# Performance work log

Measured on AMD Instinct MI355X. Metric: run time of the kernel, lower is better.

Reference implementation:

```python
"""Hybrid decoder trunk: DEPTH post-norm (DeepNorm) layers, each with parallel head groups
(differential attention + short gated convolution) behind one combined input projection and
one output projection, followed by a PEER product-key expert-retrieval channel mixer.
16 learned meta tokens are prepended before layer 0 and dropped at the end.

Inputs: x (BATCH, SEQ, D_MODEL) float32 plus all learned parameters (see setup_inputs).
Output: (BATCH, SEQ, D_MODEL).
"""
import math
import jax, jax.numpy as jnp
from jax import lax

D_MODEL = 1024
BATCH = 32
SEQ = 2048
DEPTH = 4

N_META = 16
ATTN_HEADS = 4
ATTN_DK = 64
ATTN_DV = 2 * ATTN_DK
ATTN_WIDTH = ATTN_HEADS * ATTN_DV
CONV_WIDTH = D_MODEL - ATTN_WIDTH
CONV_K = 3
MIX_WIDTH = ATTN_WIDTH + CONV_WIDTH
Q_COLS = ATTN_HEADS * 2 * ATTN_DK
K_COLS = Q_COLS
V_COLS = ATTN_WIDTH
IN_COLS = Q_COLS + K_COLS + V_COLS + 3 * CONV_WIDTH
Q_BLOCK = 128
REL_BUCKETS = 32
REL_MAX_DIST = 128
PEER_HEADS = 8
PEER_NKEYS = 128
PEER_N = PEER_NKEYS * PEER_NKEYS
PEER_DQ = 256
PEER_TOPK = 16
PEER_CHUNK = 256
DEEPNORM_ALPHA = (2 * DEPTH) ** 0.25
DEEPNORM_BETA = (8 * DEPTH) ** -0.25
LN_EPS = 1e-5
RMS_EPS = 1e-5
NEG_BIG = -1e30


def layer_norm(x, g, b):
    xf = x.astype(jnp.float32)
    mu = xf.mean(-1, keepdims=True)
    var = jnp.square(xf - mu).mean(-1, keepdims=True)
    return ((xf - mu) * lax.rsqrt(var + LN_EPS) * g.astype(jnp.float32) + b.astype(jnp.float32)).astype(x.dtype)


def t5_bucket(qpos, kpos):
    """Causal T5 bucket of distance max(q-k,0): 16 exact buckets, 16 log-spaced up to 128."""
    n = jnp.maximum(qpos[:, None] - kpos[None, :], 0)
    max_exact = REL_BUCKETS // 2
    nf = jnp.maximum(n, 1).astype(jnp.float32)
    large = max_exact + (jnp.log(nf / max_exact) / math.log(REL_MAX_DIST / max_exact)
                         * (REL_BUCKETS - max_exact)).astype(jnp.int32)
    large = jnp.minimum(large, REL_BUCKETS - 1)
    return jnp.where(n < max_exact, n, large)


def diff_attn_block(qb, qpos, k, v, kpos, rel_bias, lam):
    """qb (B,Q,H,2,DK); k (B,K,H,2,DK); v (B,K,H,DV) -> (B,Q,H,DV) float32."""
    logits = jnp.einsum('bqhmd,bkhmd->bhmqk', qb.astype(jnp.float32), k.astype(jnp.float32)) * (ATTN_DK ** -0.5)
    bias = rel_bias.astype(jnp.float32)[t5_bucket(qpos, kpos)]
    bias = jnp.transpose(bias, (2, 0, 1))[None, :, None]
    mask = kpos[None, :] <= qpos[:, None]
    logits = jnp.where(mask, logits + bias, NEG_BIG)
    p = jax.nn.softmax(logits, axis=-1)
    attn = p[:, :, 0] - lam * p[:, :, 1]
    return jnp.einsum('bhqk,bkhd->bqhd', attn, v.astype(jnp.float32))


def differential_attention(q, k, v, rel_bias, lam, subln_g, lam_init):
    """q,k (B,L,H,2,DK), v (B,L,H,DV); L = N_META + SEQ. Causal, swept in query blocks."""
    Bn, L = q.shape[0], q.shape[1]
    kpos = jnp.arange(L, dtype=jnp.int32)
    mpos = jnp.arange(N_META, dtype=jnp.int32)
    out_meta = diff_attn_block(q[:, :N_META], mpos, k[:, :N_META], v[:, :N_META], mpos, rel_bias, lam)
    n_blk = (L - N_META) // Q_BLOCK
    q_real = q[:, N_META:].reshape(Bn, n_blk, Q_BLOCK, ATTN_HEADS, 2, ATTN_DK)
    q_real = jnp.moveaxis(q_real, 1, 0)

    def one_block(args):
        qb, bi = args
        qpos = N_META + bi * Q_BLOCK + jnp.arange(Q_BLOCK, dtype=jnp.int32)
        return diff_attn_block(qb, qpos, k, v, kpos, rel_bias, lam)

    out_real = lax.map(one_block, (q_real, jnp.arange(n_blk, dtype=jnp.int32)))
    out_real = jnp.moveaxis(out_real, 0, 1).reshape(Bn, L - N_META, ATTN_HEADS, ATTN_DV)
    out = jnp.concatenate([out_meta, out_real], axis=1)
    out = out * lax.rsqrt(jnp.square(out).mean(-1, keepdims=True) + RMS_EPS)
    out = out * subln_g.astype(jnp.float32) * (1.0 - lam_init)
    return out.reshape(Bn, L, ATTN_WIDTH).astype(q.dtype)


def short_conv(z, w):
    """Causal depthwise width-3 convolution over positions. z (B,L,C), w (CONV_K,C)."""
    return lax.conv_general_dilated(z, w[:, None, :].astype(z.dtype), window_strides=(1,),
                                    padding=[(CONV_K - 1, 0)],
                                    dimension_numbers=('NWC', 'WIO', 'NWC'),
                                    feature_group_count=CONV_WIDTH)


def peer(x, w_q, sub_keys, u, v):
    """PEER: 8 heads, product keys (2 x 128 sub-keys), top-16 single-neuron experts per head."""
    Bn, L, _ = x.shape
    T = Bn * L
    n_chunks = -(-T // PEER_CHUNK)
    pad = n_chunks * PEER_CHUNK - T
    xt = jnp.pad(x.reshape(T, D_MODEL), ((0, pad), (0, 0))).reshape(n_chunks, PEER_CHUNK, D_MODEL)

    def one_chunk(xc):
        q = (xc @ w_q).reshape(PEER_CHUNK, PEER_HEADS, 2, PEER_DQ // 2)
        s = jnp.einsum('thpd,hpnd->thpn', q.astype(jnp.float32), sub_keys.astype(jnp.float32))
        s1, i1 = lax.top_k(s[:, :, 0], PEER_TOPK)
        s2, i2 = lax.top_k(s[:, :, 1], PEER_TOPK)
        cand = (s1[..., :, None] + s2[..., None, :]).reshape(PEER_CHUNK, PEER_HEADS, PEER_TOPK * PEER_TOPK)
        sc, ci = lax.top_k(cand, PEER_TOPK)
        idx = (jnp.take_along_axis(i1, ci // PEER_TOPK, axis=-1) * PEER_NKEYS
               + jnp.take_along_axis(i2, ci % PEER_TOPK, axis=-1))
        g = jax.nn.softmax(sc, axis=-1)
        ue = u[idx]
        ve = v[idx]
        act = jax.nn.gelu(jnp.einsum('td,thkd->thk', xc, ue), approximate=False)
        return jnp.einsum('thk,thkd->td', (g * act).astype(xc.dtype), ve)

    out = lax.map(one_chunk, xt)
    return out.reshape(n_chunks * PEER_CHUNK, D_MODEL)[:T].reshape(Bn, L, D_MODEL)


def setup_inputs(seed: int = 0) -> dict:
    key = jax.random.key(seed)
    ks = jax.random.split(key, 24)
    f32 = jnp.float32
    nrm = lambda k, shape, s: jax.random.normal(k, shape, f32) * s
    col_scale = jnp.concatenate([
        jnp.ones((Q_COLS + K_COLS,), f32), jnp.full((V_COLS,), DEEPNORM_BETA, f32),
        jnp.ones((2 * CONV_WIDTH,), f32), jnp.full((CONV_WIDTH,), DEEPNORM_BETA, f32)])
    return {
        "x": nrm(ks[0], (BATCH, SEQ, D_MODEL), 1.0),
        "meta_tokens": nrm(ks[1], (N_META, D_MODEL), 1.0),
        "ln_in_g": 1.0 + nrm(ks[2], (D_MODEL,), 0.02),
        "ln_in_b": nrm(ks[3], (D_MODEL,), 0.02),
        "rel_bias": nrm(ks[4], (REL_BUCKETS, ATTN_HEADS), 0.5),
        "w_in": nrm(ks[5], (DEPTH, D_MODEL, IN_COLS), D_MODEL ** -0.5) * col_scale,
        "conv_w": nrm(ks[6], (DEPTH, CONV_K, CONV_WIDTH), CONV_K ** -0.5),
        "lambda_q1": nrm(ks[7], (DEPTH, ATTN_DK), 0.1),
        "lambda_k1": nrm(ks[8], (DEPTH, ATTN_DK), 0.1),
        "lambda_q2": nrm(ks[9], (DEPTH, ATTN_DK), 0.1),
        "lambda_k2": nrm(ks[10], (DEPTH, ATTN_DK), 0.1),
        "subln_g": 1.0 + nrm(ks[11], (DEPTH, ATTN_DV), 0.02),
        "w_out": nrm(ks[12], (DEPTH, MIX_WIDTH, D_MODEL), MIX_WIDTH ** -0.5) * DEEPNORM_BETA,
        "ln1_g": 1.0 + nrm(ks[13], (DEPTH, D_MODEL), 0.02),
        "ln1_b": nrm(ks[14], (DEPTH, D_MODEL), 0.02),
        "peer_w_q": nrm(ks[15], (DEPTH, D_MODEL, PEER_HEADS * PEER_DQ), D_MODEL ** -0.5),
        "peer_sub_keys": nrm(ks[16], (DEPTH, PEER_HEADS, 2, PEER_NKEYS, PEER_DQ // 2), (PEER_DQ // 2) ** -0.5),
        "peer_u": nrm(ks[17], (DEPTH, PEER_N, D_MODEL), D_MODEL ** -0.5),
        "peer_v": nrm(ks[18], (DEPTH, PEER_N, D_MODEL), DEEPNORM_BETA * PEER_HEADS ** -0.5),
        "ln2_g": 1.0 + nrm(ks[19], (DEPTH, D_MODEL), 0.02),
        "ln2_b": nrm(ks[20], (DEPTH, D_MODEL), 0.02),
    }


def reference(x, meta_tokens, ln_in_g, ln_in_b, rel_bias, w_in, conv_w, lambda_q1, lambda_k1,
              lambda_q2, lambda_k2, subln_g, w_out, ln1_g, ln1_b, peer_w_q, peer_sub_keys,
              peer_u, peer_v, ln2_g, ln2_b):
    Bn = x.shape[0]
    meta = jnp.broadcast_to(meta_tokens[None].astype(x.dtype), (Bn, N_META, D_MODEL))
    h = jnp.concatenate([meta, x], axis=1)
    h = layer_norm(h, ln_in_g, ln_in_b)
    L = h.shape[1]
    splits = [Q_COLS, Q_COLS + K_COLS, Q_COLS + K_COLS + V_COLS,
              Q_COLS + K_COLS + V_COLS + CONV_WIDTH, Q_COLS + K_COLS + V_COLS + 2 * CONV_WIDTH]
    for l in range(DEPTH):
        lam_init = 0.8 - 0.6 * math.exp(-0.3 * l)
        lam = (jnp.exp(jnp.dot(lambda_q1[l].astype(jnp.float32), lambda_k1[l].astype(jnp.float32)))
               - jnp.exp(jnp.dot(lambda_q2[l].astype(jnp.float32), lambda_k2[l].astype(jnp.float32)))
               + lam_init)
        proj = h @ w_in[l]
        q, k, v, gb, gc, z = jnp.split(proj, splits, axis=-1)
        q = q.reshape(Bn, L, ATTN_HEADS, 2, ATTN_DK)
        k = k.reshape(Bn, L, ATTN_HEADS, 2, ATTN_DK)
        v = v.reshape(Bn, L, ATTN_HEADS, ATTN_DV)
        attn_out = differential_attention(q, k, v, rel_bias, lam, subln_g[l], lam_init)
        conv_out = gb * short_conv(gc * z, conv_w[l])
        mix = jnp.concatenate([attn_out, conv_out], axis=-1) @ w_out[l]
        h = layer_norm(DEEPNORM_ALPHA * h + mix, ln1_g[l], ln1_b[l])
        ffn = peer(h, peer_w_q[l], peer_sub_keys[l], peer_u[l], peer_v[l])
        h = layer_norm(DEEPNORM_ALPHA * h + ffn, ln2_g[l], ln2_b[l])
    return h[:, N_META:]
```

## Files before the change

### kernel.hip

```cpp
#include <hip/hip_runtime.h>
#include <hip/hip_cooperative_groups.h>
#include <cstdio>
#include <cstdint>
namespace cg = cooperative_groups;

typedef unsigned short u16;
typedef __attribute__((ext_vector_type(8))) short bf16x8;
typedef __attribute__((ext_vector_type(4))) float f32x4;
typedef __attribute__((ext_vector_type(4))) unsigned u32x4;
typedef __attribute__((ext_vector_type(2))) unsigned u32x2;
typedef __attribute__((ext_vector_type(2))) float f32x2;
#define DI __device__ __forceinline__
#define LAS __attribute__((address_space(3)))
typedef LAS char lchar;

#define DM 1024
#define NBATCH 32
#define SEQ 2048
#define NMETA 16
#define LSEQ 2064
#define TTOK 66048
#define DEPTH 4
#define INC 3072
#define LP 2112
#define PEER_N 16384
#define NTHREADS 512
#define LDS_MISC 69632
#define LDS_HALF 70656
#define LDS_XB 141312
#define LDS_BYTES 141328

#define ALPHA 1.681792830507429f
#define LOG2E 1.4426950408889634f

static constexpr size_t WS_WIN  = 0;
static constexpr size_t WS_WOUT = WS_WIN  + (size_t)4 * 3072 * 1024 * 2;
static constexpr size_t WS_WQB  = WS_WOUT + (size_t)4 * 1024 * 1024 * 2;
static constexpr size_t WS_SKB  = WS_WQB  + (size_t)4 * 1024 * 2048 * 2;
static constexpr size_t WS_WSC  = WS_SKB  + (size_t)4 * 16 * 128 * 128 * 2;
static constexpr size_t WS_UB   = WS_WSC  + (size_t)4 * 2048 * 1024 * 2;
static constexpr size_t WS_VB   = WS_UB   + (size_t)PEER_N * 1024;
static constexpr size_t WS_SU   = WS_VB   + (size_t)PEER_N * 1024;
static constexpr size_t WS_SV   = WS_SU   + (size_t)PEER_N * 4;
static constexpr size_t WS_H    = WS_SV   + (size_t)PEER_N * 4;
static constexpr size_t WS_MIX  = WS_H    + (size_t)TTOK * 1024 * 2;
static constexpr size_t WS_BIG  = WS_MIX  + (size_t)TTOK * 1024 * 2;
static constexpr size_t WS_VT   = WS_BIG  + (size_t)(TTOK + 64) * 3072 * 2;
static constexpr size_t WS_IDX  = WS_VT   + (size_t)NBATCH * 4 * 128 * LP * 2;
static constexpr size_t WS_G    = WS_IDX  + (size_t)TTOK * 128 * 4;
static constexpr size_t WS_BAR  = WS_G    + (size_t)TTOK * 128 * 4;
static constexpr size_t WS_END  = WS_BAR  + 16384;

struct Params {
  const float* in[21];
  float* out;
  char* ws;
};
#define P_X(p) ((p).in[0])
#define P_META(p) ((p).in[1])
#define P_LN_IN_G(p) ((p).in[2])
#define P_LN_IN_B(p) ((p).in[3])
#define P_REL_BIAS(p) ((p).in[4])
#define P_W_IN(p) ((p).in[5])
#define P_CONV_W(p) ((p).in[6])
#define P_LQ1(p) ((p).in[7])
#define P_LK1(p) ((p).in[8])
#define P_LQ2(p) ((p).in[9])
#define P_LK2(p) ((p).in[10])
#define P_SUBLN_G(p) ((p).in[11])
#define P_W_OUT(p) ((p).in[12])
#define P_LN1_G(p) ((p).in[13])
#define P_LN1_B(p) ((p).in[14])
#define P_W_Q(p) ((p).in[15])
#define P_SUB_KEYS(p) ((p).in[16])
#define P_PEER_U(p) ((p).in[17])
#define P_PEER_V(p) ((p).in[18])
#define P_LN2_G(p) ((p).in[19])
#define P_LN2_B(p) ((p).in[20])
#define W_WIN(p) ((u16*)((p).ws + WS_WIN))
#define W_WOUT(p) ((u16*)((p).ws + WS_WOUT))
#define W_WQB(p) ((u16*)((p).ws + WS_WQB))
#define W_SKB(p) ((u16*)((p).ws + WS_SKB))
#define W_WSC(p) ((u16*)((p).ws + WS_WSC))
#define W_UB(p) ((unsigned char*)((p).ws + WS_UB))
#define W_VB(p) ((unsigned char*)((p).ws + WS_VB))
#define W_SU(p) ((float*)((p).ws + WS_SU))
#define W_SV(p) ((float*)((p).ws + WS_SV))
#define W_H(p) ((u16*)((p).ws + WS_H))
#define W_MIX(p) ((u16*)((p).ws + WS_MIX))
#define W_PROJ(p) ((u16*)((p).ws + WS_BIG))
#define W_Y(p) ((u16*)((p).ws + WS_BIG))
#define W_VT(p) ((u16*)((p).ws + WS_VT))
#define W_IDX(p) ((int*)((p).ws + WS_IDX))
#define W_G(p) ((float*)((p).ws + WS_G))

DI u16 f2bf(float x) { unsigned u = __float_as_uint(x); u += 0x7fffu + ((u >> 16) & 1u); return (u16)(u >> 16); }
typedef __attribute__((ext_vector_type(2))) __bf16 bf16x2_t;
DI unsigned pack2(float a, float b) { const bf16x2_t v = {(__bf16)a, (__bf16)b}; return __builtin_bit_cast(unsigned, v); }
DI float bflo(unsigned w) { return __uint_as_float(w << 16); }
DI float bfhi(unsigned w) { return __uint_as_float(w & 0xffff0000u); }
DI int otid_w(int wave) { unsigned z = 0u; asm volatile("" : "+v"(z)); int t = wave * 64 + (int)__builtin_amdgcn_mbcnt_hi(~0u, __builtin_amdgcn_mbcnt_lo(~0u, z)); asm volatile("" : "+v"(t)); return t; }
#define DPP_ADD(v, ctrl) ((v) + __int_as_float(__builtin_amdgcn_update_dpp(0, __float_as_int(v), (ctrl), 0xf, 0xf, true)))
DI float wave_sum(float v) {
  v = DPP_ADD(v, 0xB1);
  v = DPP_ADD(v, 0x4E);
  v = DPP_ADD(v, 0x141);
  v = DPP_ADD(v, 0x140);
  const int iv = __float_as_int(v);
  return __int_as_float(__builtin_amdgcn_readlane(iv, 0)) + __int_as_float(__builtin_amdgcn_readlane(iv, 16)) +
         __int_as_float(__builtin_amdgcn_readlane(iv, 32)) + __int_as_float(__builtin_amdgcn_readlane(iv, 48));
}
#define DPP_MAX(v, ctrl) fmaxf((v), __int_as_float(__builtin_amdgcn_update_dpp(0, __float_as_int(v), (ctrl), 0xf, 0xf, true)))
DI float wave_max_nonneg(float v) {
  v = DPP_MAX(v, 0xB1); v = DPP_MAX(v, 0x4E); v = DPP_MAX(v, 0x141); v = DPP_MAX(v, 0x140);
  const int iv = __float_as_int(v);
  return fmaxf(fmaxf(__int_as_float(__builtin_amdgcn_readlane(iv, 0)), __int_as_float(__builtin_amdgcn_readlane(iv, 16))),
               fmaxf(__int_as_float(__builtin_amdgcn_readlane(iv, 32)), __int_as_float(__builtin_amdgcn_readlane(iv, 48))));
}
DI float shx16(float v) { return __int_as_float(__builtin_amdgcn_ds_swizzle(__float_as_int(v), 0x401F)); }
DI float shx32(float v, int idx32) { return __int_as_float(__builtin_amdgcn_ds_bpermute(idx32, __float_as_int(v))); }
DI f32x4 mfma16(bf16x8 a, bf16x8 b, f32x4 c) { return __builtin_amdgcn_mfma_f32_16x16x32_bf16(a, b, c, 0, 0, 0); }
DI float fast_exp2(float x) { return __builtin_amdgcn_exp2f(x); }

DI void convert_straight(const float* __restrict__ src, u16* __restrict__ dst, size_t n8, size_t gtid, size_t gthreads) {
  for (size_t i = gtid; i < n8; i += gthreads) {
    const f32x4 a = *(const f32x4*)(src + i * 8), b = *(const f32x4*)(src + i * 8 + 4);
    u32x4 o; o[0] = pack2(a[0], a[1]); o[1] = pack2(a[2], a[3]); o[2] = pack2(b[0], b[1]); o[3] = pack2(b[2], b[3]);
    *(u32x4*)(dst + i * 8) = o;
  }
}

DI void transpose_tile(const float* __restrict__ src, int ldn, u16* __restrict__ dst, int ldk, int k0, int n0, float* sm, int tid) {
#pragma unroll
  for (int i = 0; i < 4; ++i) {
    const int r = (tid >> 4) + 16 * i, c4 = tid & 15;
    const f32x4 v = *(const f32x4*)(src + (size_t)(k0 + r) * ldn + n0 + 4 * c4);
    sm[r * 65 + 4 * c4 + 0] = v[0]; sm[r * 65 + 4 * c4 + 1] = v[1]; sm[r * 65 + 4 * c4 + 2] = v[2]; sm[r * 65 + 4 * c4 + 3] = v[3];
  }
  __syncthreads();
#pragma unroll
  for (int i = 0; i < 2; ++i) {
    const int n = (tid >> 3) + 32 * i, kc = tid & 7;
    u32x4 o;
#pragma unroll
    for (int e = 0; e < 4; ++e) o[e] = pack2(sm[(8 * kc + 2 * e) * 65 + n], sm[(8 * kc + 2 * e + 1) * 65 + n]);
    *(u32x4*)(dst + (size_t)(n0 + n) * ldk + k0 + 8 * kc) = o;
  }
  __syncthreads();
}

template <int LAYOUT> DI int col0(int lane, int hh) { return LAYOUT ? 16 * lane + 8 * hh : hh * 512 + 8 * lane; }
template <int LAYOUT>
DI void ln_row(float (&v)[16], const float* __restrict__ g, const float* __restrict__ b, int lane) {
  float s = 0.f;
#pragma unroll
  for (int i = 0; i < 16; ++i) s += v[i];
  const float mu = wave_sum(s) * (1.0f / 1024.0f);
  float q = 0.f;
#pragma unroll
  for (int i = 0; i < 16; ++i) { const float d = v[i] - mu; q += d * d; }
  const float rstd = rsqrtf(wave_sum(q) * (1.0f / 1024.0f) + 1e-5f);
#pragma unroll
  for (int hh = 0; hh < 2; ++hh) {
    const int c = col0<LAYOUT>(lane, hh);
    const f32x4 g0 = *(const f32x4*)(g + c), g1 = *(const f32x4*)(g + c + 4), b0 = *(const f32x4*)(b + c), b1 = *(const f32x4*)(b + c + 4);
#pragma unroll
    for (int e = 0; e < 4; ++e) {
      v[hh * 8 + e] = (v[hh * 8 + e] - mu) * rstd * g0[e] + b0[e];
      v[hh * 8 + 4 + e] = (v[hh * 8 + 4 + e] - mu) * rstd * g1[e] + b1[e];
    }
  }
}
template <int LAYOUT>
DI void store_row_bf16(u16* __restrict__ dst, const float (&v)[16], int lane) {
#pragma unroll
  for (int hh = 0; hh < 2; ++hh) {
// ... 258 lines not shown
  } else {
    LAS float* S = (LAS float*)shm;
    const int tok = tid & 255, kh = tid >> 8;
    float L0[16], L1[16];
#pragma unroll
    for (int ai = 0; ai < 2; ++ai) {
      __syncthreads();
#pragma unroll
      for (int bj = 0; bj < 2; ++bj)
#pragma unroll
        for (int m = 0; m < 4; ++m)
#pragma unroll
          for (int n = 0; n < 2; ++n) {
            const int tk = bj * 128 + wc * 32 + n * 16 + fr, key = wr * 64 + m * 16 + fq * 4;
#pragma unroll
            for (int j = 0; j < 4; ++j) S[tk * 128 + ((key + j + tk) & 127)] = acc[ai][bj][m][n][j];
          }
      __syncthreads();
      float v[16];
#pragma unroll 1
      for (int ch = 0; ch < 4; ++ch) {
        float wk[16];
#pragma unroll
        for (int i = 0; i < 16; ++i) {
          const int key = kh * 64 + ch * 16 + i;
          const float x = S[tok * 128 + ((key + tok) & 127)];
          wk[i] = __uint_as_float((__float_as_uint(x) & ~127u) | (unsigned)key);
        }
        bitonic_sort16(wk);
        if (ch == 0) {
#pragma unroll
          for (int i = 0; i < 16; ++i) v[i] = wk[i];
        } else {
          merge_top16(v, wk);
        }
      }
      __syncthreads();
      if (kh == 1) {
#pragma unroll
        for (int j = 0; j < 16; ++j) S[tok * 16 + j] = v[j];
      }
      __syncthreads();
      if (kh == 0) {
        float wk[16];
#pragma unroll
        for (int j = 0; j < 16; ++j) wk[j] = S[tok * 16 + j];
        merge_top16(v, wk);
      }
#pragma unroll
      for (int j = 0; j < 16; ++j) { if (ai == 0) L0[j] = v[j]; else L1[j] = v[j]; }
    }
    __syncthreads();
    LAS unsigned* LL = (LAS unsigned*)shm;
    if (kh == 0) {
#pragma unroll
      for (int j = 0; j < 16; ++j) { LL[tok * 32 + ((j + tok) & 31)] = __float_as_uint(L0[j]); LL[tok * 32 + ((16 + j + tok) & 31)] = __float_as_uint(L1[j]); }
      float s1[16], s2[16], v[16];
#pragma unroll
      for (int j = 0; j < 16; ++j) { s1[j] = __uint_as_float(__float_as_uint(L0[j]) & ~127u); s2[j] = __uint_as_float(__float_as_uint(L1[j]) & ~127u); v[j] = -3.0e38f; }
#pragma unroll
      for (int ch = 0; ch < 4; ++ch) {
        float wk[16];
#pragma unroll
        for (int i = 0; i < 16; ++i) {
          constexpr unsigned char PAIRS[64] = {0, 1, 2, 3, 4, 5, 6, 7, 8, 9, 10, 11, 12, 13, 14, 15, 16, 17, 18, 19, 20, 21, 22, 23, 32, 33, 34, 35, 36, 48, 49, 50, 51, 64, 65, 66, 80, 81, 96, 97, 112, 113, 128, 144, 160, 176, 192, 208, 224, 240, 255, 255, 255, 255, 255, 255, 255, 255, 255, 255, 255, 255, 255, 255};
          const int code = PAIRS[ch * 16 + i];
          if (code == 255) { wk[i] = -3.0e38f; }
          else { const float sm = s1[code >> 4] + s2[code & 15]; wk[i] = __uint_as_float((__float_as_uint(sm) & ~255u) | (unsigned)code); }
        }
        if (ch == 0) {
#pragma unroll
          for (int i = 0; i < 16; ++i) v[i] = wk[i];
        } else {
          bitonic_sort16(wk);
          merge_top16(v, wk);
        }
      }
      float e[16], sum = 0.f;
      const float mx = __uint_as_float(__float_as_uint(v[0]) & ~255u);
#pragma unroll
      for (int j = 0; j < 16; ++j) { e[j] = fast_exp2((__uint_as_float(__float_as_uint(v[j]) & ~255u) - mx) * LOG2E); sum += e[j]; }
      const float inv = 1.0f / sum;
      const int hd = brow >> 8;
      int* di = W_IDX(p) + (size_t)(bcol + tok) * 128 + hd * 16;
      float* dg = W_G(p) + (size_t)(bcol + tok) * 128 + hd * 16;
#pragma unroll
      for (int q = 0; q < 4; ++q) {
        u32x4 oi; f32x4 og;
#pragma unroll
        for (int k = 0; k < 4; ++k) {
          const unsigned code = __float_as_uint(v[4 * q + k]) & 255u;
          const unsigned i1 = LL[tok * 32 + (((code >> 4) + tok) & 31)] & 127u, i2 = LL[tok * 32 + ((16 + (code & 15u) + tok) & 31)] & 127u;
          oi[k] = i1 * 128u + i2; og[k] = e[4 * q + k] * inv;
        }
        *(u32x4*)(di + 4 * q) = oi; *(f32x4*)(dg + 4 * q) = og;
      }
    }
    __syncthreads();
  }
}

#define ATT_MISC 131072
DI void attn_item(const Params& p, int layer, int b, int hh, int jq, lchar* sm, float lam, float oml, int tid) {
  const int lane = tid & 63, w = tid >> 6, g = lane >> 4, l15 = lane & 15;
  const int idx32 = (lane ^ 32) << 2;
  LAS float* tab = (LAS float*)(sm + ATT_MISC);
  LAS float* sg = tab + 208;
  __syncthreads();
  if (tid < 208) {
    const int d = tid - 80;
    float tv = -1.0e30f;
    if (d >= 0) {
      int bucket = d;
      if (d >= 16) {
        int lg = 16 + (int)(logf((float)d * (1.0f / 16.0f)) / 2.0794415416798357f * 16.0f);
        bucket = lg < 31 ? lg : 31;
      }
      tv = P_REL_BIAS(p)[bucket * 4 + hh] * LOG2E;
    }
    tab[tid] = tv;
    if (tid < 128) sg[tid] = P_SUBLN_G(p)[layer * 128 + tid] * oml;
  }
  const int q0w = 128 * jq + 16 * w;
  const int qpos = q0w + l15;
  const int qrow = b * LSEQ + (qpos < LSEQ ? qpos : LSEQ - 1);
  bf16x8 qf[2][2];
  {
    const u16* qp = W_PROJ(p) + (size_t)qrow * INC + hh * 128 + g * 8;
#pragma unroll
    for (int m = 0; m < 2; ++m)
#pragma unroll
      for (int ks = 0; ks < 2; ++ks) {
        const u32x4 raw = *(const u32x4*)(qp + m * 64 + ks * 32);
        u32x4 sc;
#pragma unroll
        for (int e = 0; e < 4; ++e) sc[e] = pack2(bflo(raw[e]) * (0.125f * LOG2E), bfhi(raw[e]) * (0.125f * LOG2E));
        qf[m][ks] = __builtin_bit_cast(bf16x8, sc);
      }
  }
  const int nkt = (2 * jq + 2) < 33 ? (2 * jq + 2) : 33;
  const char* ksrc[2]; const char* vsrc[2];
#pragma unroll
  for (int i = 0; i < 2; ++i) {
    const int bk = 2 * w + i, k16 = bk >> 2, m = (bk >> 1) & 1, ks = bk & 1;
    const int krow = 32 * (k16 >> 1) + 8 * (l15 >> 2) + 4 * (k16 & 1) + (l15 & 3);
    ksrc[i] = (const char*)(W_PROJ(p) + (size_t)(b * LSEQ + krow) * INC + 512 + hh * 128 + m * 64 + ks * 32 + g * 8);
    const int dv = 8 * bk + (lane >> 3), c = (lane & 7) ^ ((dv >> 1) & 7);
    vsrc[i] = (const char*)(W_VT(p) + ((size_t)((b * 4 + hh) * 128 + dv)) * LP + c * 8);
  }
  lchar* dmak = sm + (2 * w) * 1024 + lane * 16;
#define ATT_ISSUE(KT, SLOT) do { const size_t _ko = (size_t)(KT) * (64 * INC * 2), _vo = (size_t)(KT) * 128; lchar* _d = dmak + (SLOT) * 32768; \
    __builtin_amdgcn_global_load_lds((const unsigned*)(ksrc[0] + _ko), (LAS unsigned*)(_d), 16, 0, 0); \
    __builtin_amdgcn_global_load_lds((const unsigned*)(ksrc[1] + _ko), (LAS unsigned*)(_d + 1024), 16, 0, 0); \
    __builtin_amdgcn_global_load_lds((const unsigned*)(vsrc[0] + _vo), (LAS unsigned*)(_d + 16384), 16, 0, 0); \
    __builtin_amdgcn_global_load_lds((const unsigned*)(vsrc[1] + _vo), (LAS unsigned*)(_d + 16384 + 1024), 16, 0, 0); } while (0)
  int voff[2];
#pragma unroll
  for (int kk = 0; kk < 2; ++kk) voff[kk] = l15 * 128 + (((4 * kk + g) ^ ((l15 >> 1) & 7)) * 16);

  f32x4 O[2][8];
#pragma unroll
  for (int m = 0; m < 2; ++m)
#pragma unroll
    for (int dt = 0; dt < 8; ++dt) O[m][dt] = (f32x4){0.f, 0.f, 0.f, 0.f};
  float mrun[2] = {0.f, 0.f};
  f32x4 Osum[2] = {(f32x4){0.f, 0.f, 0.f, 0.f}, (f32x4){0.f, 0.f, 0.f, 0.f}};
  bf16x8 ones;
  { const short o1 = (l15 == 0) ? (short)0x3f80 : (short)0; ones = (bf16x8){o1, o1, o1, o1, o1, o1, o1, o1}; }

  WAIT_V(0);
  __syncthreads();
  const float tfar = tab[207];
  ATT_ISSUE(0, 0);
  ATT_ISSUE((1 < nkt ? 1 : nkt - 1), 1);
  for (int kt = 0; kt < nkt; ++kt) {
    { const int kn = (kt + 2 < nkt) ? kt + 2 : nkt - 1; ATT_ISSUE(kn, (kt + 2) & 3); }
    WAIT_V(8); BAR;
    if (64 * kt <= q0w + 15) {
      const lchar* kb = sm + (kt & 3) * 32768;
// ... 197 lines not shown
  const u16* X = which == 1 ? W_MIX(p) : W_H(p);
  const int nN = which == 0 ? 12 : (which == 1 ? 4 : 8);
  int pm, pn;
  for (int i = 0; tile_order(i, 258, nN, pm, pn); ++i) {
    const bool vt = (which == 0) && (pn == 4 || pn == 5);
    const int mode = which == 0 ? (vt ? EPI_VT : EPI_PROJ) : (which == 1 ? EPI_OUT : EPI_TOPK);
    int tid = tid0;
    asm volatile("" : "+v"(tid));
    gemm256_tile(p, mode, layer, vt ? X : W, vt ? W : X, vt ? pm * 256 : pn * 256, vt ? pn * 256 : pm * 256, (lchar*)smem, tid);
  }
}

DI void phase_attn(const Params& p, int layer, char* smem, int wave) {
  const int tid = otid_w(wave), lane = tid & 63, hb = tid >> 8, htid = tid & 255;
  const float lam_init = 0.8f - 0.6f * expf(-0.3f * (float)layer);
  float d1 = P_LQ1(p)[layer * 64 + lane] * P_LK1(p)[layer * 64 + lane], d2 = P_LQ2(p)[layer * 64 + lane] * P_LK2(p)[layer * 64 + lane];
  d1 = wave_sum(d1); d2 = wave_sum(d2);
  const float lam = expf(d1) - expf(d2) + lam_init;
  for (int rd = 0; rd * (int)gridDim.x < 2176; ++rd) {
    const int o = rd * gridDim.x + ((rd & 1) ? (int)gridDim.x - 1 - (int)blockIdx.x : (int)blockIdx.x);
    if (o < 2176) { const int jq = 16 - (o >> 7), bh = o & 127; attn_item(p, layer, bh >> 2, bh & 3, jq, (lchar*)smem, lam, 1.0f - lam_init, tid); }
  }
  for (int it = blockIdx.x; it < 2064; it += gridDim.x) conv_item(p, layer, it * 2 + hb, htid);
}

DI void phase_ln(const Params& p, int layer, int which, int wave) {
  const int tid = otid_w(wave), lane = tid & 63, wid = tid >> 6;
  const int nblk = gridDim.x, bid = blockIdx.x;
  const float* lg = (which ? P_LN2_G(p) : P_LN1_G(p)) + layer * DM;
  const float* lb = (which ? P_LN2_B(p) : P_LN1_B(p)) + layer * DM;
  const bool final_out = which && (layer == DEPTH - 1);
  for (int t = bid * 8 + wid; t < TTOK; t += nblk * 8) {
    float v[16];
    load_row_bf16<0>(W_Y(p) + (size_t)t * DM, v, lane);
    ln_row<0>(v, lg, lb, lane);
    if (final_out) {
      const int b = t / LSEQ, pos = t - b * LSEQ;
      if (pos >= NMETA) {
        float* dst = p.out + ((size_t)b * SEQ + pos - NMETA) * DM;
#pragma unroll
        for (int hh = 0; hh < 2; ++hh) {
          *(f32x4*)(dst + hh * 512 + 8 * lane) = (f32x4){v[hh * 8], v[hh * 8 + 1], v[hh * 8 + 2], v[hh * 8 + 3]};
          *(f32x4*)(dst + hh * 512 + 8 * lane + 4) = (f32x4){v[hh * 8 + 4], v[hh * 8 + 5], v[hh * 8 + 6], v[hh * 8 + 7]};
        }
      }
    } else {
      store_row_bf16<0>(W_H(p) + (size_t)t * DM, v, lane);
    }
  }
  if (which) return;
  for (int r = bid * 8 + wid; r < 2 * PEER_N; r += nblk * 8) {
    const bool isv = r >= PEER_N;
    const int e = isv ? r - PEER_N : r;
    const float* src = (isv ? P_PEER_V(p) : P_PEER_U(p)) + ((size_t)layer * PEER_N + e) * DM + 16 * lane;
    f32x4 a[4];
#pragma unroll
    for (int k = 0; k < 4; ++k) a[k] = *(const f32x4*)(src + 4 * k);
    float am = 0.f;
#pragma unroll
    for (int k = 0; k < 4; ++k) am = fmaxf(am, fmaxf(fmaxf(fabsf(a[k][0]), fabsf(a[k][1])), fmaxf(fabsf(a[k][2]), fabsf(a[k][3]))));
    am = wave_max_nonneg(am);
    const float top = isv ? 224.0f : 127.0f;
    const float sc = am > 0.f ? top / am : 1.0f;
    if (lane == 0) (isv ? W_SV(p) : W_SU(p))[e] = am > 0.f ? am / top : 1.0f;
    u32x4 o;
#pragma unroll
    for (int k = 0; k < 4; ++k) {
      if (isv) {
        int w = 0;
        w = __builtin_amdgcn_cvt_pk_fp8_f32(a[k][0] * sc, a[k][1] * sc, w, false);
        w = __builtin_amdgcn_cvt_pk_fp8_f32(a[k][2] * sc, a[k][3] * sc, w, true);
        o[k] = (unsigned)w;
      } else {
        const int q0 = __float2int_rn(a[k][0] * sc), q1 = __float2int_rn(a[k][1] * sc), q2 = __float2int_rn(a[k][2] * sc), q3 = __float2int_rn(a[k][3] * sc);
        o[k] = ((unsigned)q0 & 255u) | (((unsigned)q1 & 255u) << 8) | (((unsigned)q2 & 255u) << 16) | ((unsigned)q3 << 24);
      }
    }
    *(u32x4*)((isv ? W_VB(p) : W_UB(p)) + (size_t)(lane >> 3) * (PEER_N * 128) + (size_t)e * 128 + 16 * (lane & 7)) = o;
  }
}

#define DPP_F(v, ctrl) __int_as_float(__builtin_amdgcn_update_dpp(0, __float_as_int(v), (ctrl), 0xf, 0xf, true))
#define PEER_META(T, IA, IB, HA, HB) do { const int _t = (T) < TTOK ? (T) : wslot; \
    IA = W_IDX(p)[(size_t)_t * 128 + lane]; IB = W_IDX(p)[(size_t)_t * 128 + 64 + lane]; \
    const u16* _hp = W_H(p) + (size_t)_t * DM + x * 128 + 16 * c; HA = *(const u32x4*)(_hp); HB = *(const u32x4*)(_hp + 8); } while (0)
#define PEER_GATHER(TAB, IA, IB, RR) do { _Pragma("unroll") for (int g = 0; g < 16; ++g) { \
    const unsigned _e = (unsigned)__builtin_amdgcn_ds_bpermute(bp0 + 32 * (g & 7), g < 8 ? IA : IB); RR[g] = *(const u32x4*)((TAB) + (_e * 128u + c16)); } } while (0)
#define PEER_UNPACK(XS, HA, HB) do { _Pragma("unroll") for (int e = 0; e < 4; ++e) { \
    XS[e] = (f32x2){bflo(HA[e]), bfhi(HA[e])}; XS[4 + e] = (f32x2){bflo(HB[e]), bfhi(HB[e])}; } } while (0)

#define DPP_I(v, ctrl) __builtin_amdgcn_update_dpp(0, (v), (ctrl), 0xf, 0xf, true)
DI void phase_peer_dots(const Params& p, int layer, int wave) {
  const int tid = otid_w(wave), lane = tid & 63, wid = tid >> 6, c = lane & 7, r = lane >> 3;
  const int x = blockIdx.x & 7, wslot = (blockIdx.x >> 3) * 8 + wid, nslot = (gridDim.x >> 3) * 8;
  const unsigned char* ub = W_UB(p) + (size_t)x * (PEER_N * 128);
  const unsigned c16 = (unsigned)c * 16u;
  u16* pd = W_Y(p);
  const int bp0 = 4 * r;
  int iAa, iBa, iAb, iBb;
  u32x4 hAa, hBa, hAb, hBb, rrA[16], rrB[16];
  int xq[4];
  float xscale;
#define DOTS_QUANT(HA, HB) do { float _xv[16]; \
    _Pragma("unroll") for (int e = 0; e < 4; ++e) { _xv[2 * e] = bflo(HA[e]); _xv[2 * e + 1] = bfhi(HA[e]); _xv[8 + 2 * e] = bflo(HB[e]); _xv[8 + 2 * e + 1] = bfhi(HB[e]); } \
    float _am = 0.f; _Pragma("unroll") for (int e = 0; e < 16; ++e) _am = fmaxf(_am, fabsf(_xv[e])); \
    _am = DPP_MAX(_am, 0xB1); _am = DPP_MAX(_am, 0x4E); _am = DPP_MAX(_am, 0x141); \
    const float _qs = _am > 0.f ? 127.0f / _am : 0.f; xscale = _am * (1.0f / 127.0f); \
    _Pragma("unroll") for (int k = 0; k < 4; ++k) { \
      const int q0 = __float2int_rn(_xv[4 * k] * _qs), q1 = __float2int_rn(_xv[4 * k + 1] * _qs), q2 = __float2int_rn(_xv[4 * k + 2] * _qs), q3 = __float2int_rn(_xv[4 * k + 3] * _qs); \
      xq[k] = (int)(((unsigned)q0 & 255u) | (((unsigned)q1 & 255u) << 8) | (((unsigned)q2 & 255u) << 16) | ((unsigned)q3 << 24)); } } while (0)
#define DOTS_COMPUTE(T, RR) do { if ((T) < TTOK) { int pA = 0, pB = 0; \
    _Pragma("unroll") for (int g = 0; g < 16; ++g) { int d = 0; \
      _Pragma("unroll") for (int k = 0; k < 4; ++k) d = __builtin_amdgcn_sdot4((int)RR[g][k], xq[k], d, false); \
      d += DPP_I(d, 0xB1); d += DPP_I(d, 0x4E); d += DPP_I(d, 0x141); \
      if (c == (g & 7)) { if (g < 8) pA = d; else pB = d; } } \
    u16* _dst = pd + ((size_t)(T) * 8 + x) * 128 + 8 * c + r; \
    _dst[0] = (u16)(pack2((float)pA * xscale, 0.f) & 0xffffu); _dst[64] = (u16)(pack2((float)pB * xscale, 0.f) & 0xffffu); } } while (0)
  int t = wslot;
  PEER_META(t, iAa, iBa, hAa, hBa);
  PEER_META(t + nslot, iAb, iBb, hAb, hBb);
  PEER_GATHER(ub, iAa, iBa, rrA);
  for (; t < TTOK; t += 2 * nslot) {
    DOTS_QUANT(hAa, hBa);
    PEER_META(t + 2 * nslot, iAa, iBa, hAa, hBa);
    PEER_GATHER(ub, iAb, iBb, rrB);
    DOTS_COMPUTE(t, rrA);
    DOTS_QUANT(hAb, hBb);
    PEER_META(t + 3 * nslot, iAb, iBb, hAb, hBb);
    PEER_GATHER(ub, iAa, iBa, rrA);
    DOTS_COMPUTE(t + nslot, rrB);
  }
#undef DOTS_COMPUTE
#undef DOTS_QUANT
}

DI void phase_peer_w(const Params& p, int layer, int wave) {
  const int tid = otid_w(wave), lane = tid & 63, wid = tid >> 6;
  const u16* pd = W_Y(p);
  for (int t = blockIdx.x * 8 + wid; t < TTOK; t += gridDim.x * 8) {
#pragma unroll
    for (int hf = 0; hf < 2; ++hf) {
      const int j = hf * 64 + lane;
      float sacc = 0.f;
#pragma unroll
      for (int xx = 0; xx < 8; ++xx) sacc += __uint_as_float(((unsigned)pd[((size_t)t * 8 + xx) * 128 + j]) << 16);
      const int e = W_IDX(p)[(size_t)t * 128 + j];
      const float act = sacc * W_SU(p)[e];
      W_G(p)[(size_t)t * 128 + j] = W_G(p)[(size_t)t * 128 + j] * (0.5f * act * (1.0f + erff(act * 0.7071067811865476f))) * W_SV(p)[e];
    }
  }
}

#define PEER_META_V(T, IA, IB, WA, WB, HR) do { const int _t = (T) < TTOK ? (T) : wslot; \
    IA = W_IDX(p)[(size_t)_t * 128 + lane]; IB = W_IDX(p)[(size_t)_t * 128 + 64 + lane]; \
    WA = W_G(p)[(size_t)_t * 128 + lane]; WB = W_G(p)[(size_t)_t * 128 + 64 + lane]; \
    HR = *(const u32x2*)(W_H(p) + (size_t)_t * DM + ocol); } while (0)
DI float swap32_add(float a, float b) {
  const u32x2 r = __builtin_amdgcn_permlane32_swap(__float_as_uint(a), __float_as_uint(b), false, false);
  return __uint_as_float(r[0]) + __uint_as_float(r[1]);
}
DI float swap16_add(float a, float b) {
  const u32x2 r = __builtin_amdgcn_permlane16_swap(__float_as_uint(a), __float_as_uint(b), false, false);
  return __uint_as_float(r[0]) + __uint_as_float(r[1]);
}
DI void phase_peer_v(const Params& p, int layer, int wave) {
  const int tid = otid_w(wave), lane = tid & 63, wid = tid >> 6, c = lane & 7, r = lane >> 3;
  const int x = blockIdx.x & 7, wslot = (blockIdx.x >> 3) * 8 + wid, nslot = (gridDim.x >> 3) * 8;
  const unsigned char* vb = W_VB(p) + (size_t)x * (PEER_N * 128);
  const unsigned c16 = (unsigned)c * 16u;
  u16* y2 = W_Y(p);
  const int bp0 = 4 * r;
  const int ocol = x * 128 + 16 * c + 4 * ((lane >> 4) & 1) + 8 * (lane >> 5);
  int iAa, iBa, iAb, iBb;
  float wAa, wBa, wAb, wBb, wA, wB;
  u32x2 hRa, hRb, hR;
  u32x4 rrA[16], rrB[16];
#define V_COMPUTE(T, RR) do { if ((T) < TTOK) { f32x2 acc[8]; \
    _Pragma("unroll") for (int i = 0; i < 8; ++i) acc[i] = (f32x2){0.f, 0.f}; \
    _Pragma("unroll") for (int g = 0; g < 16; ++g) { \
      const float wj = __int_as_float(__builtin_amdgcn_ds_bpermute(bp0 + 32 * (g & 7), __float_as_int(g < 8 ? wA : wB))); \
      const f32x2 wj2 = (f32x2){wj, wj}; \
      _Pragma("unroll") for (int k = 0; k < 4; ++k) { \
        const f32x2 lo = __builtin_amdgcn_cvt_pk_f32_fp8((int)RR[g][k], false), hi = __builtin_amdgcn_cvt_pk_f32_fp8((int)RR[g][k], true); \
        acc[2 * k] += wj2 * lo; acc[2 * k + 1] += wj2 * hi; } } \
    float P8[8], Q4[4]; \
    _Pragma("unroll") for (int i = 0; i < 8; ++i) P8[i] = swap32_add(acc[i >> 1][i & 1], acc[(i + 8) >> 1][i & 1]);     \
    _Pragma("unroll") for (int i = 0; i < 4; ++i) Q4[i] = swap16_add(P8[i], P8[i + 4]);                                 \
    _Pragma("unroll") for (int i = 0; i < 4; ++i) Q4[i] += DPP_F(Q4[i], 0x128);                                         \
    if ((lane & 8) == 0) { u32x2 _o; \
      _o[0] = pack2(ALPHA * bflo(hR[0]) + Q4[0], ALPHA * bfhi(hR[0]) + Q4[1]); \
      _o[1] = pack2(ALPHA * bflo(hR[1]) + Q4[2], ALPHA * bfhi(hR[1]) + Q4[3]); \
      *(u32x2*)(y2 + (size_t)(T) * DM + ocol) = _o; } } } while (0)
  int t = wslot;
  PEER_META_V(t, iAa, iBa, wAa, wBa, hRa);
  PEER_META_V(t + nslot, iAb, iBb, wAb, wBb, hRb);
  PEER_GATHER(vb, iAa, iBa, rrA);
  for (; t < TTOK; t += 2 * nslot) {
    wA = wAa; wB = wBa; hR = hRa;
    PEER_META_V(t + 2 * nslot, iAa, iBa, wAa, wBa, hRa);
    PEER_GATHER(vb, iAb, iBb, rrB);
    V_COMPUTE(t, rrA);
    wA = wAb; wB = wBb; hR = hRb;
    PEER_META_V(t + 3 * nslot, iAb, iBb, wAb, wBb, hRb);
    PEER_GATHER(vb, iAa, iBa, rrA);
    V_COMPUTE(t + nslot, rrB);
  }
#undef V_COMPUTE
}

#define XB_TMO      128
#define XB_XCNT(j)  (256  + 64 * (j))
#define XB_XSUB(j)  (1280 + 64 * (j))
#define XB_XGEN(j)  (2304 + 64 * (j))
#define XB_TOP      3328
#define XB_TOPGEN   3392
#define XCD_BAR_WORDS 3456
#define XB_SPIN_CAP (1u << 22)
DI unsigned xb_ld(unsigned* p)              { return __hip_atomic_load(p, __ATOMIC_RELAXED, __HIP_MEMORY_SCOPE_AGENT); }
DI unsigned xb_add(unsigned* p, unsigned v) { return __hip_atomic_fetch_add(p, v, __ATOMIC_RELAXED, __HIP_MEMORY_SCOPE_AGENT); }
DI unsigned xb_xcc_id() { return (unsigned)__builtin_amdgcn_s_getreg((3 << 11) | 20) & 0xFu; }
#define XB_SPIN(cond, bar) do { unsigned _sp = 0; while (cond) { __builtin_amdgcn_s_sleep(1); \
    if ((++_sp & 255u) == 0u) { if (xb_ld(&(bar)[XB_TMO])) break; if (_sp > XB_SPIN_CAP) { atomicAdd(&(bar)[XB_TMO], 1u); break; } } } } while (0)
DI bool is_thread0(int wave) { unsigned z = 0u; asm volatile("" : "+v"(z)); return wave == 0 && __builtin_amdgcn_mbcnt_hi(~0u, __builtin_amdgcn_mbcnt_lo(~0u, z)) == 0u; }
DI void xcd_barrier_complete(unsigned* bar, unsigned x, unsigned& nloc, unsigned& nx) {
  const unsigned G = gridDim.x;
  unsigned sum, cnt, mine, sp = 0u;
  for (;;) {
    sum = 0u; cnt = 0u; mine = 0u;
#pragma unroll
    for (unsigned j = 0; j < 16; ++j) { const unsigned c = xb_ld(&bar[XB_XCNT(j)]); sum += c; cnt += (c > 0u) ? 1u : 0u; mine = (j == x) ? c : mine; }
    if (sum == G) break;
    __builtin_amdgcn_s_sleep(1);
    if ((++sp & 255u) == 0u) { if (xb_ld(&bar[XB_TMO])) break; if (sp > XB_SPIN_CAP) { atomicAdd(&bar[XB_TMO], 1u); break; } }
  }
  nloc = mine > 0u ? mine : 1u; nx = cnt > 0u ? cnt : 1u;
}
DI void xcd_barrier(unsigned* bar, volatile LAS unsigned* st, int wave) {
  asm volatile("s_waitcnt vmcnt(0)" ::: "memory");
  __syncthreads();
  if (is_thread0(wave)) {
    const unsigned x = xb_xcc_id();
    __builtin_amdgcn_s_waitcnt(0);
    unsigned nloc = st[0], nx = st[1];
    if (nloc == 0u) { xcd_barrier_complete(bar, x, nloc, nx); st[0] = nloc; st[1] = nx; }
    const unsigned old = xb_add(&bar[XB_XSUB(x)], 1u);
    const unsigned gen = old / nloc;
    if (old + 1u == (gen + 1u) * nloc) {
      __builtin_amdgcn_fence(__ATOMIC_RELEASE, "agent");
      asm volatile("s_waitcnt vmcnt(0)" ::: "memory");
      const unsigned og = xb_add(&bar[XB_TOP], 1u);
      const unsigned tg = og / nx;
      if (og + 1u == (tg + 1u) * nx) xb_add(&bar[XB_TOPGEN], 1u);
      else XB_SPIN(xb_ld(&bar[XB_TOPGEN]) == tg, bar);
      __builtin_amdgcn_fence(__ATOMIC_ACQUIRE, "agent");
      xb_add(&bar[XB_XGEN(x)], 1u);
      asm volatile("s_waitcnt vmcnt(0)" ::: "memory");
    } else {
      XB_SPIN(xb_ld(&bar[XB_XGEN(x)]) == gen, bar);
      __builtin_amdgcn_fence(__ATOMIC_ACQUIRE, "agent");
      asm volatile("s_waitcnt vmcnt(0)" ::: "memory");
    }
  }
  __syncthreads();
// ... 52 lines not shown
```

Measured before the change: 11.84 ms.

## Store PEER indices and weights as 16-bit and load per-row vectors instead of bpermute

Expert indices are stored as u16 rather than int, and the routing weights are written as bf16 to a new buffer. The dots and value phases now load 16 contiguous entries per 8-lane row with vector loads, which removes the ds_bpermute broadcasts. The dots reduction is replaced by a DPP reduce-scatter, and the output layout of the partial dot products changes to match. This lowers metadata traffic and LDS-permute instructions in the PEER gather loops, at the cost of bf16 precision on the expert weights and more registers for the index vectors.

```diff
diff --git a/kernel.hip b/kernel.hip
--- a/kernel.hip
+++ b/kernel.hip
@@ -48,7 +48,8 @@
 static constexpr size_t WS_VT   = WS_BIG  + (size_t)(TTOK + 64) * 3072 * 2;
 static constexpr size_t WS_IDX  = WS_VT   + (size_t)NBATCH * 4 * 128 * LP * 2;
 static constexpr size_t WS_G    = WS_IDX  + (size_t)TTOK * 128 * 4;
-static constexpr size_t WS_BAR  = WS_G    + (size_t)TTOK * 128 * 4;
+static constexpr size_t WS_W16  = WS_G    + (size_t)TTOK * 128 * 4;
+static constexpr size_t WS_BAR  = WS_W16  + (size_t)TTOK * 128 * 2;
 static constexpr size_t WS_END  = WS_BAR  + 16384;
 
 struct Params {
@@ -91,7 +92,8 @@
 #define W_PROJ(p) ((u16*)((p).ws + WS_BIG))
 #define W_Y(p) ((u16*)((p).ws + WS_BIG))
 #define W_VT(p) ((u16*)((p).ws + WS_VT))
-#define W_IDX(p) ((int*)((p).ws + WS_IDX))
+#define W_IDX(p) ((u16*)((p).ws + WS_IDX))
+#define W_W16(p) ((u16*)((p).ws + WS_W16))
 #define W_G(p) ((float*)((p).ws + WS_G))
 
 DI u16 f2bf(float x) { unsigned u = __float_as_uint(x); u += 0x7fffu + ((u >> 16) & 1u); return (u16)(u >> 16); }
@@ -516,19 +518,20 @@
       for (int j = 0; j < 16; ++j) { e[j] = fast_exp2((__uint_as_float(__float_as_uint(v[j]) & ~255u) - mx) * LOG2E); sum += e[j]; }
       const float inv = 1.0f / sum;
       const int hd = brow >> 8;
-      int* di = W_IDX(p) + (size_t)(bcol + tok) * 128 + hd * 16;
+      u16* di = W_IDX(p) + (size_t)(bcol + tok) * 128 + hd * 16;
       float* dg = W_G(p) + (size_t)(bcol + tok) * 128 + hd * 16;
-#pragma unroll
-      for (int q = 0; q < 4; ++q) {
-        u32x4 oi; f32x4 og;
-#pragma unroll
-        for (int k = 0; k < 4; ++k) {
-          const unsigned code = __float_as_uint(v[4 * q + k]) & 255u;
-          const unsigned i1 = LL[tok * 32 + (((code >> 4) + tok) & 31)] & 127u, i2 = LL[tok * 32 + ((16 + (code & 15u) + tok) & 31)] & 127u;
-          oi[k] = i1 * 128u + i2; og[k] = e[4 * q + k] * inv;
-        }
-        *(u32x4*)(di + 4 * q) = oi; *(f32x4*)(dg + 4 * q) = og;
-      }
+      unsigned eid[16];
+#pragma unroll
+      for (int k = 0; k < 16; ++k) {
+        const unsigned code = __float_as_uint(v[k]) & 255u;
+        const unsigned i1 = LL[tok * 32 + (((code >> 4) + tok) & 31)] & 127u, i2 = LL[tok * 32 + ((16 + (code & 15u) + tok) & 31)] & 127u;
+        eid[k] = i1 * 128u + i2;
+      }
+#pragma unroll
+      for (int q = 0; q < 4; ++q) *(f32x4*)(dg + 4 * q) = (f32x4){e[4 * q] * inv, e[4 * q + 1] * inv, e[4 * q + 2] * inv, e[4 * q + 3] * inv};
+#pragma unroll
+      for (int q = 0; q < 2; ++q)
+        *(u32x4*)(di + 8 * q) = (u32x4){eid[8 * q] | (eid[8 * q + 1] << 16), eid[8 * q + 2] | (eid[8 * q + 3] << 16), eid[8 * q + 4] | (eid[8 * q + 5] << 16), eid[8 * q + 6] | (eid[8 * q + 7] << 16)};
     }
     __syncthreads();
   }
@@ -892,22 +895,31 @@
 
 #define DPP_F(v, ctrl) __int_as_float(__builtin_amdgcn_update_dpp(0, __float_as_int(v), (ctrl), 0xf, 0xf, true))
 #define PEER_META(T, IA, IB, HA, HB) do { const int _t = (T) < TTOK ? (T) : wslot; \
-    IA = W_IDX(p)[(size_t)_t * 128 + lane]; IB = W_IDX(p)[(size_t)_t * 128 + 64 + lane]; \
+    IA = *(const u32x4*)(W_IDX(p) + (size_t)_t * 128 + r * 16); IB = *(const u32x4*)(W_IDX(p) + (size_t)_t * 128 + r * 16 + 8); \
     const u16* _hp = W_H(p) + (size_t)_t * DM + x * 128 + 16 * c; HA = *(const u32x4*)(_hp); HB = *(const u32x4*)(_hp + 8); } while (0)
 #define PEER_GATHER(TAB, IA, IB, RR) do { _Pragma("unroll") for (int g = 0; g < 16; ++g) { \
-    const unsigned _e = (unsigned)__builtin_amdgcn_ds_bpermute(bp0 + 32 * (g & 7), g < 8 ? IA : IB); RR[g] = *(const u32x4*)((TAB) + (_e * 128u + c16)); } } while (0)
+    const unsigned _w = (g < 8 ? IA : IB)[(g >> 1) & 3]; const unsigned _e = (g & 1) ? (_w >> 16) : (_w & 0xffffu); RR[g] = *(const u32x4*)((TAB) + (_e * 128u + c16)); } } while (0)
 #define PEER_UNPACK(XS, HA, HB) do { _Pragma("unroll") for (int e = 0; e < 4; ++e) { \
     XS[e] = (f32x2){bflo(HA[e]), bfhi(HA[e])}; XS[4 + e] = (f32x2){bflo(HB[e]), bfhi(HB[e])}; } } while (0)
 
 #define DPP_I(v, ctrl) __builtin_amdgcn_update_dpp(0, (v), (ctrl), 0xf, 0xf, true)
+DI int reduce_scatter8(int d0, int d1, int d2, int d3, int d4, int d5, int d6, int d7, int c) {
+  const bool b2 = c >= 4, b1 = (c & 2) != 0, b0 = (c & 1) != 0;
+  const int e0 = (b2 ? d4 : d0) + DPP_I(b2 ? d0 : d4, 0x141);
+  const int e1 = (b2 ? d5 : d1) + DPP_I(b2 ? d1 : d5, 0x141);
+  const int e2 = (b2 ? d6 : d2) + DPP_I(b2 ? d2 : d6, 0x141);
+  const int e3 = (b2 ? d7 : d3) + DPP_I(b2 ? d3 : d7, 0x141);
+  const int f0 = (b1 ? e2 : e0) + DPP_I(b1 ? e0 : e2, 0x4E);
+  const int f1 = (b1 ? e3 : e1) + DPP_I(b1 ? e1 : e3, 0x4E);
+  return (b0 ? f1 : f0) + DPP_I(b0 ? f0 : f1, 0xB1);
+}
 DI void phase_peer_dots(const Params& p, int layer, int wave) {
   const int tid = otid_w(wave), lane = tid & 63, wid = tid >> 6, c = lane & 7, r = lane >> 3;
   const int x = blockIdx.x & 7, wslot = (blockIdx.x >> 3) * 8 + wid, nslot = (gridDim.x >> 3) * 8;
   const unsigned char* ub = W_UB(p) + (size_t)x * (PEER_N * 128);
   const unsigned c16 = (unsigned)c * 16u;
   u16* pd = W_Y(p);
-  const int bp0 = 4 * r;
-  int iAa, iBa, iAb, iBb;
+  u32x4 iAa, iBa, iAb, iBb;
   u32x4 hAa, hBa, hAb, hBb, rrA[16], rrB[16];
   int xq[4];
   float xscale;
@@ -919,13 +931,14 @@
     _Pragma("unroll") for (int k = 0; k < 4; ++k) { \
       const int q0 = __float2int_rn(_xv[4 * k] * _qs), q1 = __float2int_rn(_xv[4 * k + 1] * _qs), q2 = __float2int_rn(_xv[4 * k + 2] * _qs), q3 = __float2int_rn(_xv[4 * k + 3] * _qs); \
       xq[k] = (int)(((unsigned)q0 & 255u) | (((unsigned)q1 & 255u) << 8) | (((unsigned)q2 & 255u) << 16) | ((unsigned)q3 << 24)); } } while (0)
-#define DOTS_COMPUTE(T, RR) do { if ((T) < TTOK) { int pA = 0, pB = 0; \
+#define DOTS_COMPUTE(T, RR) do { if ((T) < TTOK) { int dd[16]; \
     _Pragma("unroll") for (int g = 0; g < 16; ++g) { int d = 0; \
       _Pragma("unroll") for (int k = 0; k < 4; ++k) d = __builtin_amdgcn_sdot4((int)RR[g][k], xq[k], d, false); \
-      d += DPP_I(d, 0xB1); d += DPP_I(d, 0x4E); d += DPP_I(d, 0x141); \
-      if (c == (g & 7)) { if (g < 8) pA = d; else pB = d; } } \
-    u16* _dst = pd + ((size_t)(T) * 8 + x) * 128 + 8 * c + r; \
-    _dst[0] = (u16)(pack2((float)pA * xscale, 0.f) & 0xffffu); _dst[64] = (u16)(pack2((float)pB * xscale, 0.f) & 0xffffu); } } while (0)
+      dd[g] = d; } \
+    const int pA = reduce_scatter8(dd[0], dd[1], dd[2], dd[3], dd[4], dd[5], dd[6], dd[7], c); \
+    const int pB = reduce_scatter8(dd[8], dd[9], dd[10], dd[11], dd[12], dd[13], dd[14], dd[15], c); \
+    u16* _dst = pd + ((size_t)(T) * 8 + x) * 128 + r * 16 + c;        \
+    _dst[0] = (u16)(pack2((float)pA * xscale, 0.f) & 0xffffu); _dst[8] = (u16)(pack2((float)pB * xscale, 0.f) & 0xffffu); } } while (0)
   int t = wslot;
   PEER_META(t, iAa, iBa, hAa, hBa);
   PEER_META(t + nslot, iAb, iBb, hAb, hBb);
@@ -956,14 +969,15 @@
       for (int xx = 0; xx < 8; ++xx) sacc += __uint_as_float(((unsigned)pd[((size_t)t * 8 + xx) * 128 + j]) << 16);
       const int e = W_IDX(p)[(size_t)t * 128 + j];
       const float act = sacc * W_SU(p)[e];
-      W_G(p)[(size_t)t * 128 + j] = W_G(p)[(size_t)t * 128 + j] * (0.5f * act * (1.0f + erff(act * 0.7071067811865476f))) * W_SV(p)[e];
+      const float wv = W_G(p)[(size_t)t * 128 + j] * (0.5f * act * (1.0f + erff(act * 0.7071067811865476f))) * W_SV(p)[e];
+      W_W16(p)[(size_t)t * 128 + j] = (u16)(pack2(wv, 0.f) & 0xffffu);
     }
   }
 }
 
 #define PEER_META_V(T, IA, IB, WA, WB, HR) do { const int _t = (T) < TTOK ? (T) : wslot; \
-    IA = W_IDX(p)[(size_t)_t * 128 + lane]; IB = W_IDX(p)[(size_t)_t * 128 + 64 + lane]; \
-    WA = W_G(p)[(size_t)_t * 128 + lane]; WB = W_G(p)[(size_t)_t * 128 + 64 + lane]; \
+    IA = *(const u32x4*)(W_IDX(p) + (size_t)_t * 128 + r * 16); IB = *(const u32x4*)(W_IDX(p) + (size_t)_t * 128 + r * 16 + 8); \
+    WA = *(const u32x4*)(W_W16(p) + (size_t)_t * 128 + r * 16); WB = *(const u32x4*)(W_W16(p) + (size_t)_t * 128 + r * 16 + 8); \
     HR = *(const u32x2*)(W_H(p) + (size_t)_t * DM + ocol); } while (0)
 DI float swap32_add(float a, float b) {
   const u32x2 r = __builtin_amdgcn_permlane32_swap(__float_as_uint(a), __float_as_uint(b), false, false);
@@ -979,16 +993,15 @@
   const unsigned char* vb = W_VB(p) + (size_t)x * (PEER_N * 128);
   const unsigned c16 = (unsigned)c * 16u;
   u16* y2 = W_Y(p);
-  const int bp0 = 4 * r;
   const int ocol = x * 128 + 16 * c + 4 * ((lane >> 4) & 1) + 8 * (lane >> 5);
-  int iAa, iBa, iAb, iBb;
-  float wAa, wBa, wAb, wBb, wA, wB;
+  u32x4 iAa, iBa, iAb, iBb;
+  u32x4 wAa, wBa, wAb, wBb, wA, wB;
   u32x2 hRa, hRb, hR;
   u32x4 rrA[16], rrB[16];
 #define V_COMPUTE(T, RR) do { if ((T) < TTOK) { f32x2 acc[8]; \
     _Pragma("unroll") for (int i = 0; i < 8; ++i) acc[i] = (f32x2){0.f, 0.f}; \
     _Pragma("unroll") for (int g = 0; g < 16; ++g) { \
-      const float wj = __int_as_float(__builtin_amdgcn_ds_bpermute(bp0 + 32 * (g & 7), __float_as_int(g < 8 ? wA : wB))); \
+      const unsigned _ww = (g < 8 ? wA : wB)[(g >> 1) & 3]; const float wj = (g & 1) ? bfhi(_ww) : bflo(_ww); \
       const f32x2 wj2 = (f32x2){wj, wj}; \
       _Pragma("unroll") for (int k = 0; k < 4; ++k) { \
         const f32x2 lo = __builtin_amdgcn_cvt_pk_f32_fp8((int)RR[g][k], false), hi = __builtin_amdgcn_cvt_pk_f32_fp8((int)RR[g][k], true); \
```

Result: faster. 11.60 ms (-2.0%).
